# Kernel optimization log

Hardware: AMD Instinct MI355X
Metric: run time of the kernel (lower is better)

The kernel has to match this reference:

```python
"""Hybrid parallel-branch backbone for a flow-matching generator over latent tokens.

Runs DEPTH layers of one trunk. Each layer is a single adaLN-modulated mixer sub-layer.
Three softmax token mixers run in parallel on the same normalised input:
  A: grouped-query attention with per-head QK RMS-norm and 2-D axial rotary positions,
  B: multi-head latent attention (low-rank compressed KV, decoupled 2-D rotary key),
  C: differential attention (difference of two softmax maps, learned lambda, per-head subln).
Each branch output is multiplied by its own SiLU gate path, projected to D_MODEL,
merged by per-channel sigmoid gates, and passed through one output projection.
Context tokens are an un-noised prefix that shares all layer weights, is modulated by
c_ctx, and reads only context keys; latent queries read all context keys plus all
latent keys in one softmax.

Inputs:  x (BATCH, SEQ, D_MODEL), c (BATCH, D_MODEL), ctx (BATCH, CTX_LEN, D_MODEL),
         c_ctx (D_MODEL,), per-layer parameters stacked on a leading DEPTH axis.
Output:  latent stream (BATCH, SEQ, D_MODEL).
"""
import math
import jax
import jax.numpy as jnp
from jax import lax
import numpy as np

D_MODEL = 2048
BATCH = 4
SEQ = 4096
DEPTH = 4

GRID_W = 64
CTX_LEN = 256
Q_BLOCK = 128
ROPE_THETA = 10000.0
EPS = 1e-6

HEAD_DIM = 128
BRANCH_WIDTH = 1024
N_BRANCHES = 3
GQA_HEADS = 8
GQA_KV_HEADS = 2
GQA_GROUP = GQA_HEADS // GQA_KV_HEADS
MLA_HEADS = 8
MLA_NOPE = 128
MLA_ROPE = 64
MLA_V = 128
MLA_KV_RANK = 512
DIFF_HEADS = 8
DIFF_QK = 64
DIFF_V = 128

IN_SIZES = (
    GQA_HEADS * HEAD_DIM,
    GQA_KV_HEADS * HEAD_DIM,
    GQA_KV_HEADS * HEAD_DIM,
    MLA_HEADS * (MLA_NOPE + MLA_ROPE),
    MLA_KV_RANK,
    MLA_ROPE,
    DIFF_HEADS * 2 * DIFF_QK,
    DIFF_HEADS * 2 * DIFF_QK,
    DIFF_HEADS * DIFF_V,
    N_BRANCHES * BRANCH_WIDTH,
    N_BRANCHES * D_MODEL,
)
IN_COLS = sum(IN_SIZES)


def rms_norm(x, w):
    x32 = x.astype(jnp.float32)
    y = x32 * lax.rsqrt(jnp.mean(jnp.square(x32), axis=-1, keepdims=True) + EPS)
    return (y * w.astype(jnp.float32)).astype(x.dtype)


def axial_rope_tables(pos_row, pos_col, rot_dim):
    axis_dim = rot_dim // 2
    inv_freq = ROPE_THETA ** (-jnp.arange(0, axis_dim, 2, dtype=jnp.float32) / axis_dim)
    ang_r = pos_row[:, None] * inv_freq
    ang_c = pos_col[:, None] * inv_freq
    ang = jnp.concatenate([ang_r, ang_r, ang_c, ang_c], axis=-1)
    return jnp.cos(ang), jnp.sin(ang)


def rotate_half(x):
    x1, x2 = jnp.split(x, 2, axis=-1)
    return jnp.concatenate([-x2, x1], axis=-1)


def apply_axial_rope(x, tab):
    cos, sin = tab
    shape = (cos.shape[0],) + (1,) * (x.ndim - 3) + (cos.shape[1],)
    cos = cos.reshape(shape).astype(x.dtype)
    sin = sin.reshape(shape).astype(x.dtype)
    xr, xc = jnp.split(x, 2, axis=-1)
    rot = jnp.concatenate([rotate_half(xr), rotate_half(xc)], axis=-1)
    return x * cos + rot * sin


def attn_probs(q, k):
    s = jnp.einsum('bqhgd,bkhd->bhgqk', q.astype(jnp.float32), k.astype(jnp.float32))
    return jax.nn.softmax(s * (q.shape[-1] ** -0.5), axis=-1)


def attn_apply(p, v):
    return jnp.einsum('bhgqk,bkhd->bqhgd', p.astype(v.dtype), v)


def sweep_query_blocks(fn, qs):
    b, n = qs[0].shape[:2]
    nblk = n // Q_BLOCK
    to_blocks = lambda a: jnp.moveaxis(a.reshape((b, nblk, Q_BLOCK) + a.shape[2:]), 1, 0)
    from_blocks = lambda a: jnp.moveaxis(a, 0, 1).reshape((b, n) + a.shape[3:])
    out = lax.map(fn, tuple(to_blocks(q) for q in qs))
    return jax.tree_util.tree_map(from_blocks, out)


def stream_qkv(h, p, tabs):
    b, n, _ = h.shape
    splits = [int(i) for i in np.cumsum(IN_SIZES)[:-1]]
    (gq, gk, gv, mq, mckv, mkr, dq, dk, dv, gate_in, merge_in) = jnp.split(h @ p['w_in'], splits, axis=-1)
    gq = rms_norm(gq.reshape(b, n, GQA_KV_HEADS, GQA_GROUP, HEAD_DIM), p['gqa_q_norm'])
    gk = rms_norm(gk.reshape(b, n, GQA_KV_HEADS, HEAD_DIM), p['gqa_k_norm'])
    gv = gv.reshape(b, n, GQA_KV_HEADS, HEAD_DIM)
    mq = mq.reshape(b, n, MLA_HEADS, 1, MLA_NOPE + MLA_ROPE)
    mq_nope = rms_norm(mq[..., :MLA_NOPE], p['mla_q_nope_norm'])
    mq_rope = rms_norm(mq[..., MLA_NOPE:], p['mla_q_rope_norm'])
    c_kv = rms_norm(mckv, p['mla_kv_norm'])
    mk_nope = rms_norm((c_kv @ p['mla_w_uk']).reshape(b, n, MLA_HEADS, MLA_NOPE), p['mla_k_nope_norm'])
    mv = (c_kv @ p['mla_w_uv']).reshape(b, n, MLA_HEADS, MLA_V)
    mk_rope = rms_norm(mkr, p['mla_k_rope_norm'])[:, :, None, :]
    dq = rms_norm(dq.reshape(b, n, DIFF_HEADS, 2, DIFF_QK), p['diff_q_norm'])
    dk = rms_norm(dk.reshape(b, n, DIFF_HEADS, 2, DIFF_QK), p['diff_k_norm'])
    dv = dv.reshape(b, n, DIFF_HEADS, DIFF_V)
    if tabs is not None:
        gq = apply_axial_rope(gq, tabs[HEAD_DIM])
        gk = apply_axial_rope(gk, tabs[HEAD_DIM])
        mq_rope = apply_axial_rope(mq_rope, tabs[MLA_ROPE])
        mk_rope = apply_axial_rope(mk_rope, tabs[MLA_ROPE])
        dq = apply_axial_rope(dq, tabs[DIFF_QK])
        dk = apply_axial_rope(dk, tabs[DIFF_QK])
    mq = jnp.concatenate([mq_nope, mq_rope], axis=-1)
    mk = jnp.concatenate([mk_nope, jnp.broadcast_to(mk_rope, (b, n, MLA_HEADS, MLA_ROPE))], axis=-1)
    queries = (gq, mq, dq[:, :, :, 0:1, :], dq[:, :, :, 1:2, :])
    kv = (gk, gv, mk, mv, dk[:, :, :, 0, :], dk[:, :, :, 1, :], dv)
    return queries, kv, gate_in, merge_in


def attend_all(queries, kv, lam):
    gq, mq, dq1, dq2 = queries
    gk, gv, mk, mv, dk1, dk2, dv = kv
    o_a = attn_apply(attn_probs(gq, gk), gv)
    o_b = attn_apply(attn_probs(mq, mk), mv)
    o_c = attn_apply(attn_probs(dq1, dk1) - lam * attn_probs(dq2, dk2), dv)
    return o_a, o_b, o_c


def merge_branches(outs, gate_in, merge_in, p, lam_init):
    o_a, o_b, o_c = outs
    b, n = gate_in.shape[:2]
    o_c = rms_norm(o_c.reshape(b, n, DIFF_HEADS, DIFF_V), p['diff_subln']) * (1.0 - lam_init)
    branches = (o_a.reshape(b, n, BRANCH_WIDTH), o_b.reshape(b, n, BRANCH_WIDTH), o_c.reshape(b, n, BRANCH_WIDTH))
    g = jnp.split(jax.nn.silu(gate_in), N_BRANCHES, axis=-1)
    m = jnp.split(jax.nn.sigmoid(merge_in + p['b_merge']), N_BRANCHES, axis=-1)
    y = (m[0] * ((branches[0] * g[0]) @ p['w_br_gqa'])
         + m[1] * ((branches[1] * g[1]) @ p['w_br_mla'])
         + m[2] * ((branches[2] * g[2]) @ p['w_br_diff']))
    return y @ p['w_out']


def setup_inputs(seed: int = 0) -> dict:
    key = jax.random.key(seed)
    ks = jax.random.split(key, 32)
    counter = iter(range(32))

    def nrm(shape, scale):
        return jax.random.normal(ks[next(counter)], shape, jnp.float32) * scale

    def gain(dim):
        return 1.0 + nrm((DEPTH, dim), 0.02)

    L = DEPTH
    return {
        'x': nrm((BATCH, SEQ, D_MODEL), 1.0),
        'c': nrm((BATCH, D_MODEL), 1.0),
        'ctx': nrm((BATCH, CTX_LEN, D_MODEL), 1.0),
        'c_ctx': nrm((D_MODEL,), 1.0),
        'norm_w': gain(D_MODEL),
        'w_ada': nrm((L, D_MODEL, 3 * D_MODEL), 0.5 * D_MODEL ** -0.5),
        'b_ada': nrm((L, 3 * D_MODEL), 0.01),
        'w_in': nrm((L, D_MODEL, IN_COLS), D_MODEL ** -0.5),
        'b_merge': nrm((L, N_BRANCHES * D_MODEL), 0.01),
        'gqa_q_norm': gain(HEAD_DIM),
        'gqa_k_norm': gain(HEAD_DIM),
        'mla_q_nope_norm': gain(MLA_NOPE),
        'mla_q_rope_norm': gain(MLA_ROPE),
        'mla_kv_norm': gain(MLA_KV_RANK),
        'mla_w_uk': nrm((L, MLA_KV_RANK, MLA_HEADS * MLA_NOPE), MLA_KV_RANK ** -0.5),
        'mla_w_uv': nrm((L, MLA_KV_RANK, MLA_HEADS * MLA_V), MLA_KV_RANK ** -0.5),
        'mla_k_nope_norm': gain(MLA_NOPE),
        'mla_k_rope_norm': gain(MLA_ROPE),
        'diff_q_norm': gain(DIFF_QK),
        'diff_k_norm': gain(DIFF_QK),
        'diff_lambda_q1': nrm((L, DIFF_QK), 0.1),
        'diff_lambda_k1': nrm((L, DIFF_QK), 0.1),
        'diff_lambda_q2': nrm((L, DIFF_QK), 0.1),
        'diff_lambda_k2': nrm((L, DIFF_QK), 0.1),
        'diff_subln': gain(DIFF_V),
        'w_br_gqa': nrm((L, BRANCH_WIDTH, D_MODEL), BRANCH_WIDTH ** -0.5),
        'w_br_mla': nrm((L, BRANCH_WIDTH, D_MODEL), BRANCH_WIDTH ** -0.5),
        'w_br_diff': nrm((L, BRANCH_WIDTH, D_MODEL), BRANCH_WIDTH ** -0.5),
        'w_out': nrm((L, D_MODEL, D_MODEL), D_MODEL ** -0.5),
    }


def reference(x, c, ctx, c_ctx, norm_w, w_ada, b_ada, w_in, b_merge,
              gqa_q_norm, gqa_k_norm,
              mla_q_nope_norm, mla_q_rope_norm, mla_kv_norm, mla_w_uk, mla_w_uv,
              mla_k_nope_norm, mla_k_rope_norm,
              diff_q_norm, diff_k_norm, diff_lambda_q1, diff_lambda_k1,
              diff_lambda_q2, diff_lambda_k2, diff_subln,
              w_br_gqa, w_br_mla, w_br_diff, w_out):
    n = x.shape[1]
    rows = n // GRID_W
    pos_row = jnp.repeat(jnp.arange(rows, dtype=jnp.float32), GRID_W)
    pos_col = jnp.tile(jnp.arange(GRID_W, dtype=jnp.float32), rows)
    tabs = {d: axial_rope_tables(pos_row, pos_col, d) for d in (HEAD_DIM, MLA_ROPE, DIFF_QK)}

    silu_c = jax.nn.silu(c)
    silu_cc = jax.nn.silu(c_ctx)
    for l in range(DEPTH):
        p = dict(
            w_in=w_in[l], b_merge=b_merge[l],
            gqa_q_norm=gqa_q_norm[l], gqa_k_norm=gqa_k_norm[l],
            mla_q_nope_norm=mla_q_nope_norm[l], mla_q_rope_norm=mla_q_rope_norm[l],
            mla_kv_norm=mla_kv_norm[l], mla_w_uk=mla_w_uk[l], mla_w_uv=mla_w_uv[l],
            mla_k_nope_norm=mla_k_nope_norm[l], mla_k_rope_norm=mla_k_rope_norm[l],
            diff_q_norm=diff_q_norm[l], diff_k_norm=diff_k_norm[l], diff_subln=diff_subln[l],
            w_br_gqa=w_br_gqa[l], w_br_mla=w_br_mla[l], w_br_diff=w_br_diff[l], w_out=w_out[l],
        )
        shift, scale, gate = jnp.split(silu_c @ w_ada[l] + b_ada[l], 3, axis=-1)
        shift_c, scale_c, gate_c = jnp.split(silu_cc @ w_ada[l] + b_ada[l], 3, axis=-1)
        h_lat = rms_norm(x, norm_w[l]) * (1.0 + scale[:, None, :]) + shift[:, None, :]
        h_ctx = rms_norm(ctx, norm_w[l]) * (1.0 + scale_c) + shift_c

        q_lat, kv_lat, gate_lat, merge_lat = stream_qkv(h_lat, p, tabs)
        q_ctx, kv_ctx, gate_ctx, merge_ctx = stream_qkv(h_ctx, p, None)

        lam_init = 0.8 - 0.6 * math.exp(-0.3 * l)
        lam = (jnp.exp(jnp.sum(diff_lambda_q1[l].astype(jnp.float32) * diff_lambda_k1[l].astype(jnp.float32)))
               - jnp.exp(jnp.sum(diff_lambda_q2[l].astype(jnp.float32) * diff_lambda_k2[l].astype(jnp.float32)))
               + lam_init)

        kv_all = tuple(jnp.concatenate([kc, kl], axis=1) for kc, kl in zip(kv_ctx, kv_lat))
        o_lat = sweep_query_blocks(lambda qb: attend_all(qb, kv_all, lam), q_lat)
        out_lat = merge_branches(o_lat, gate_lat, merge_lat, p, lam_init)
        if l < DEPTH - 1:
            o_ctx = attend_all(q_ctx, kv_ctx, lam)
            out_ctx = merge_branches(o_ctx, gate_ctx, merge_ctx, p, lam_init)
            ctx = ctx + gate_c * out_ctx
        x = x + gate[:, None, :] * out_lat
    return x
```

## Files before the change

### kernel.hip

```cpp
#include <hip/hip_runtime.h>
#include <hip/hip_cooperative_groups.h>
#include <cstdio>
#include <cstdint>
namespace cg = cooperative_groups;

#ifndef MK_MASK
#define MK_MASK 127
#endif
#ifndef MK_ATYPE
#define MK_ATYPE 7
#endif
#ifndef MK_G1T
#define MK_G1T 127
#endif
#ifndef ATT_SD_A
#define ATT_SD_A 2
#endif
#ifndef ATT_SD_B
#define ATT_SD_B 1
#endif
#ifndef ATT_SD_C
#define ATT_SD_C 2
#endif
#ifndef ATT_DBL_B
#define ATT_DBL_B true
#endif
#ifndef ATT_DBL
#define ATT_DBL false
#endif
#ifndef QKT_GRP
#define QKT_GRP 0
#endif
#ifndef MK_COOP
#define MK_COOP 1
#endif

#define LAS __attribute__((address_space(3)))
typedef unsigned short bf16_t;
typedef short bf16x8 __attribute__((ext_vector_type(8)));
typedef short s16x4 __attribute__((ext_vector_type(4)));
typedef float f32x4 __attribute__((ext_vector_type(4)));
typedef float f32x16 __attribute__((ext_vector_type(16)));
typedef unsigned u32x4 __attribute__((ext_vector_type(4)));
typedef unsigned u32x2 __attribute__((ext_vector_type(2)));

constexpr int DM = 2048, NBATCH = 4, SEQ = 4096, CTXL = 256, DEPTH = 4;
constexpr int MLAT = NBATCH * SEQ, MCTX = NBATCH * CTXL, MTOT = MLAT + MCTX;
constexpr int INC = 15936, NIN = 16128;
constexpr float EPS = 1e-6f;
#ifndef MK_REP_ST
#define MK_REP_ST -1
#endif
constexpr int PPL = 6 + (MK_REP_ST >= 0 ? 1 : 0);
constexpr int NPH = 1 + PPL * DEPTH;

constexpr size_t alignup(size_t x) { return (x + 255) / 256 * 256; }
constexpr size_t WS_MOD = 0;
constexpr size_t WS_TC64 = WS_MOD + alignup((size_t)DEPTH * 5 * 6144 * 4);
constexpr size_t WS_TS64 = WS_TC64 + 4096, WS_TC128 = WS_TS64 + 4096, WS_TS128 = WS_TC128 + 8192;
constexpr size_t WS_LAM = WS_TS128 + 8192;
constexpr size_t WS_BAR = WS_LAM + 256;
constexpr size_t WS_WIN = WS_BAR + 16384;
constexpr size_t WS_WUP = WS_WIN + (size_t)DEPTH * NIN * DM * 2;
constexpr size_t WS_WBR = WS_WUP + (size_t)DEPTH * 2048 * 512 * 2;
constexpr size_t WS_WOUT = WS_WBR + (size_t)DEPTH * 2048 * 3072 * 2;
constexpr size_t WS_H = WS_WOUT + (size_t)DEPTH * 2048 * 2048 * 2;
constexpr size_t WS_QA = WS_H + (size_t)MTOT * 2048 * 2;
constexpr size_t WS_KA = WS_QA + (size_t)MTOT * 1024 * 2;
constexpr size_t WS_VA = WS_KA + (size_t)MTOT * 256 * 2;
constexpr size_t WS_QB = WS_VA + (size_t)MTOT * 256 * 2;
constexpr size_t WS_KB = WS_QB + (size_t)MTOT * 1536 * 2;
constexpr size_t WS_CKV = WS_KB + (size_t)MTOT * 1536 * 2;
constexpr size_t WS_VB = WS_CKV + (size_t)MTOT * 512 * 2;
constexpr size_t WS_QC = WS_VB + (size_t)MTOT * 1024 * 2;
constexpr size_t WS_KC = WS_QC + (size_t)MTOT * 1024 * 2;
constexpr size_t WS_VC = WS_KC + (size_t)MTOT * 1024 * 2;
constexpr size_t WS_GATE = WS_VC + (size_t)MTOT * 1024 * 2;
constexpr size_t WS_MRG = WS_GATE + (size_t)MTOT * 3072 * 2;
constexpr size_t WS_BR = WS_MRG + (size_t)MTOT * 6144 * 2;
constexpr size_t WS_Y = WS_BR + (size_t)MTOT * 3072 * 2;
constexpr size_t WS_SS = WS_Y + (size_t)MTOT * 2048 * 2;
constexpr size_t WS_CTXW = WS_SS + (size_t)MTOT * 8 * 4;
constexpr size_t WS_SCR = WS_CTXW + (size_t)MCTX * DM * 4;
constexpr size_t WS_END = WS_SCR + (size_t)256 * 64 * 512 * 4;

constexpr int RING_BYTES = 131072, XCH_OFF = RING_BYTES, LDS_BYTES = 147456;

__device__ __forceinline__ float bf2f(unsigned h) { return __uint_as_float(h << 16); }
__device__ __forceinline__ unsigned cvt_pk_bf16(float lo, float hi) { unsigned r; asm volatile("v_cvt_pk_bf16_f32 %0, %1, %2" : "=v"(r) : "v"(lo), "v"(hi)); return r; }
__device__ __forceinline__ float wave_sum(float v) {
#pragma unroll
    for (int o = 1; o < 64; o <<= 1) v += __shfl_xor(v, o);
    return v;
}
__device__ __forceinline__ float sigm_f(float x) { return __builtin_amdgcn_rcpf(1.f + __builtin_amdgcn_exp2f(-1.4426950408889634f * x)); }
__device__ __forceinline__ float silu_f(float x) { return x * sigm_f(x); }
__device__ __forceinline__ unsigned cvt_pk_bf16_safe(float lo, float hi) { unsigned r; asm volatile("s_nop 1\n\tv_cvt_pk_bf16_f32 %0, %1, %2" : "=v"(r) : "v"(lo), "v"(hi)); return r; }
__device__ __forceinline__ void store8_safe(bf16_t* p, f32x4 a, f32x4 b) {
    u32x4 w; w.x = cvt_pk_bf16_safe(a[0], a[1]); w.y = cvt_pk_bf16_safe(a[2], a[3]); w.z = cvt_pk_bf16_safe(b[0], b[1]); w.w = cvt_pk_bf16_safe(b[2], b[3]);
    *(u32x4*)p = w;
}
__device__ __forceinline__ void store8(bf16_t* p, f32x4 a, f32x4 b) {
    u32x4 w; w.x = cvt_pk_bf16(a[0], a[1]); w.y = cvt_pk_bf16(a[2], a[3]); w.z = cvt_pk_bf16(b[0], b[1]); w.w = cvt_pk_bf16(b[2], b[3]);
    *(u32x4*)p = w;
}

namespace pg8 {
constexpr int BM = 256, BK = 64, HALF = 128, HTB = HALF * BK * 2, NXCD = 8, WGM = 8;
__host__ __device__ __forceinline__ int lds_byte(int r, int c) { const int st = (r >> 4) * 2 + (c >> 5), rr = r & 15, cc = c & 31, ob = rr * 64 + cc * 2; return st * 1024 + (ob ^ (((ob >> 9) & 1) << 5)); }
__host__ __device__ __forceinline__ void stage_rc(int b, int& R, int& C) { const int st = b / 1024, sb = b % 1024, swz = sb ^ (((sb >> 9) & 1) << 5); R = (st >> 1) * 16 + swz / 64; C = (st & 1) * 32 + (swz % 64) / 2; }
__host__ __device__ __forceinline__ int perm32(int rho) { const int n = rho >> 4, i = rho & 15; return 8 * (i >> 2) + 4 * n + (i & 3); }

struct Unit { int pm, pn; };
struct Gemm { const bf16_t* A; const bf16_t* Bt; int M, N, K; };
struct StaticOrder {
    int nM, nN, nwg, G, c;
    __device__ void init(int M, int N, int G_, int c_) { nM = M / BM; nN = N / BM; nwg = nM * nN; G = G_; c = c_; }
    __device__ bool next(int i, Unit& u) const {
        const long L = (long)i * G + c; if (L >= nwg) return false;
        int wgid = (int)L; { const int q = nwg / NXCD, r = nwg % NXCD, xcd = wgid % NXCD, off = wgid / NXCD; wgid = (xcd < r ? xcd * (q + 1) : r * (q + 1) + (xcd - r) * q) + off; }
        const int nig = WGM * nN, gid = wgid / nig, fm = gid * WGM, gsz = (nM - fm) < WGM ? (nM - fm) : WGM;
        u.pm = fm + ((wgid % nig) % gsz); u.pn = (wgid % nig) / gsz; return true;
    }
};

template <class Epi>
__device__ __forceinline__ void gemm_phase(LAS unsigned char* lds, const Gemm g, const StaticOrder& S, const Epi& E, const int tid) {
    const int wid = __builtin_amdgcn_readfirstlane(tid >> 6), lane = tid & 63, wr = wid >> 2, wc = wid & 3, fr = lane & 15, fq = lane >> 4;
    const int K = g.K, nt = K / BK;
    unsigned voffA[2], voffB[2];
#pragma unroll
    for (int i = 0; i < 2; ++i) { int R, C; stage_rc(tid * 16 + i * 8192, R, C); const int Rb = (R & ~31) + perm32(R & 31);
        voffA[i] = (unsigned)(R * K + C) * 2u; voffB[i] = (unsigned)(Rb * K + C) * 2u; }
    const size_t kstep = (size_t)(BK * 2);
    const size_t hstep = (size_t)HALF * K * 2;
    const size_t tstep = 2 * hstep;
    const unsigned ldsw = (unsigned)wid * 1024u;
    const int aoff = lds_byte(wr * 64 + fr, fq * 8), boff = lds_byte(wc * 32 + fr, fq * 8);
#define PG8_SA(b, h) (((b) * 2 + (h)) * HTB)
#define PG8_SB(b, h) ((4 + (b) * 2 + (h)) * HTB)
#define PG8_STAGE(bufoff, gbase, voff) do { _Pragma("unroll") for (int _i = 0; _i < 2; ++_i) \
        __builtin_amdgcn_global_load_lds((const unsigned*)((const char*)(gbase) + (voff)[_i]), (LAS unsigned*)(lds + (bufoff) + ldsw + _i * 8192), 16, 0, 0); } while (0)
#define PG8_LDA(dst, b, h) do { _Pragma("unroll") for (int m = 0; m < 4; ++m) _Pragma("unroll") for (int k = 0; k < 2; ++k) dst[m][k] = *(const LAS bf16x8*)(lds + PG8_SA(b, h) + aoff + m * 2048 + k * 1024); } while (0)
#define PG8_LDB(dst, b, h) do { _Pragma("unroll") for (int n = 0; n < 2; ++n) _Pragma("unroll") for (int k = 0; k < 2; ++k) dst[n][k] = *(const LAS bf16x8*)(lds + PG8_SB(b, h) + boff + n * 2048 + k * 1024); } while (0)
#define PG8_MMA(ai, bj, At, Bt) do { __builtin_amdgcn_s_setprio(1); _Pragma("unroll") for (int m = 0; m < 4; ++m) _Pragma("unroll") for (int n = 0; n < 2; ++n) _Pragma("unroll") for (int k = 0; k < 2; ++k) \
        acc[ai][bj][m][n] = __builtin_amdgcn_mfma_f32_16x16x32_bf16(Bt[n][k], At[m][k], acc[ai][bj][m][n], 0, 0, 0); __builtin_amdgcn_s_setprio(0); } while (0)
#define PG8_WAIT_V(n) asm volatile("s_waitcnt vmcnt(" #n ")" ::: "memory")
#define PG8_WAIT_L(n) asm volatile("s_waitcnt lgkmcnt(" #n ")" ::: "memory")
#define PG8_BAR __builtin_amdgcn_s_barrier()
#define PG8_SCHED __builtin_amdgcn_sched_barrier(0)
    Unit cur, nxt; int ui = 0;
    if (!S.next(0, cur)) return;
    f32x4 acc[2][2][4][2];
#pragma unroll
    for (int a = 0; a < 2; ++a)
#pragma unroll
        for (int b = 0; b < 2; ++b)
#pragma unroll
            for (int m = 0; m < 4; ++m)
#pragma unroll
                for (int n = 0; n < 2; ++n) acc[a][b][m][n] = (f32x4){0.f, 0.f, 0.f, 0.f};
    bf16x8 At[4][2], B0[2][2], B1[2][2];
    const char* cA = (const char*)g.A + (size_t)cur.pm * tstep; const char* cB = (const char*)g.Bt + (size_t)cur.pn * tstep;
    PG8_STAGE(PG8_SB(0, 0), cB, voffB); PG8_STAGE(PG8_SB(0, 1), cB + hstep, voffB); PG8_STAGE(PG8_SA(0, 0), cA, voffA); PG8_STAGE(PG8_SA(0, 1), cA + hstep, voffA);
    if (wr == 1) PG8_BAR;
    PG8_WAIT_V(2); PG8_BAR;
    PG8_STAGE(PG8_SB(1, 0), cB + kstep, voffB); PG8_STAGE(PG8_SA(1, 0), cA + kstep, voffA); PG8_STAGE(PG8_SB(1, 1), cB + hstep + kstep, voffB);
    PG8_WAIT_V(6); PG8_BAR;
    for (;;) {
        const bool has_next = S.next(ui + 1, nxt);
        const char* nA = has_next ? (const char*)g.A + (size_t)nxt.pm * tstep : cA; const char* nB = has_next ? (const char*)g.Bt + (size_t)nxt.pn * tstep : cB;
        for (int t = 0; t < nt; t += 2) {
            const bool last = (t == nt - 2);
            const char* a1 = cA + (size_t)(t + 1) * kstep;
            const char* a2 = last ? nA : cA + (size_t)(t + 2) * kstep; const char* b2 = last ? nB : cB + (size_t)(t + 2) * kstep;
            const char* a3 = a2 + kstep; const char* b3 = b2 + kstep;
            if constexpr (Epi::MID) { if (t == 16 || t == 32) { int fr_ = fr, fq_ = fq, wr_ = wr, wc_ = wc;
                asm volatile("" : "+v"(fr_), "+v"(fq_)); asm volatile("" : "+s"(wr_), "+s"(wc_));
                E.mid(acc, cur, t >> 4, wr_, wc_, fr_, fq_); PG8_WAIT_V(0); PG8_SCHED; } }
            PG8_LDB(B0, 0, 0); PG8_LDB(B1, 0, 1); PG8_SCHED; PG8_LDA(At, 0, 0); PG8_STAGE(PG8_SA(1, 1), a1 + hstep, voffA);
            PG8_WAIT_V(8); PG8_WAIT_L(0); PG8_BAR; PG8_MMA(0, 0, At, B0); PG8_MMA(0, 1, At, B1); PG8_BAR; PG8_SCHED;
            PG8_LDA(At, 0, 1); PG8_STAGE(PG8_SB(0, 0), b2, voffB); PG8_STAGE(PG8_SB(0, 1), b2 + hstep, voffB); PG8_STAGE(PG8_SA(0, 0), a2, voffA);
            PG8_WAIT_V(8); PG8_WAIT_L(0); PG8_BAR; PG8_MMA(1, 0, At, B0); PG8_MMA(1, 1, At, B1); PG8_BAR; PG8_SCHED;
            PG8_LDB(B0, 1, 0); PG8_LDB(B1, 1, 1); PG8_SCHED; PG8_LDA(At, 1, 0); PG8_STAGE(PG8_SA(0, 1), a2 + hstep, voffA);
            PG8_WAIT_V(8); PG8_WAIT_L(0); PG8_BAR; PG8_MMA(0, 0, At, B0); PG8_MMA(0, 1, At, B1); PG8_BAR; PG8_SCHED;
            PG8_LDA(At, 1, 1); PG8_STAGE(PG8_SB(1, 0), b3, voffB); PG8_STAGE(PG8_SB(1, 1), b3 + hstep, voffB); PG8_STAGE(PG8_SA(1, 0), a3, voffA);
            PG8_WAIT_V(8); PG8_WAIT_L(0); PG8_BAR; PG8_MMA(1, 0, At, B0); PG8_MMA(1, 1, At, B1); PG8_BAR; PG8_SCHED;
        }
        if (wr == 0) PG8_BAR;
        { int fr_ = fr, fq_ = fq, wr_ = wr, wc_ = wc, wid_ = wid;
          asm volatile("" : "+v"(fr_), "+v"(fq_)); asm volatile("" : "+s"(wr_), "+s"(wc_), "+s"(wid_));
          E(acc, cur, wr_, wc_, fr_, fq_, wid_); }
        if (!has_next) break;
#pragma unroll
        for (int a = 0; a < 2; ++a)
#pragma unroll
            for (int b = 0; b < 2; ++b)
#pragma unroll
                for (int m = 0; m < 4; ++m)
#pragma unroll
                    for (int n = 0; n < 2; ++n) acc[a][b][m][n] = (f32x4){0.f, 0.f, 0.f, 0.f};
        cur = nxt; cA = nA; cB = nB; ++ui;
        if (wr == 1) PG8_BAR;
    }
    PG8_WAIT_V(0);
    PG8_BAR;
#undef PG8_SA
#undef PG8_SB
#undef PG8_STAGE
#undef PG8_LDA
#undef PG8_LDB
#undef PG8_MMA
#undef PG8_WAIT_V
#undef PG8_WAIT_L
#undef PG8_BAR
#undef PG8_SCHED
}
}
using pg8::Unit;

__device__ __forceinline__ int in_src_col(int n) {
    const int tile = n >> 8, s = n & 255, bj = s >> 7, wc = (s >> 5) & 3, c = s & 31;
    const int d128 = 64 * (wc & 1) + 32 * bj + c, g128 = wc >> 1;
    const int d64 = 32 * (c >> 4) + 16 * bj + (c & 15), g64 = wc;
    if (tile < 4) return (tile * 2 + g128) * 128 + d128;
    if (tile == 4) return 1024 + g128 * 128 + d128;
    if (tile == 5) return 1280 + s;
    if (tile < 10) return 1536 + ((tile - 6) * 2 + g128) * 192 + d128;
    if (tile < 12) return 1536 + ((tile - 10) * 4 + g64) * 192 + 128 + d64;
    if (tile < 14) return 3072 + (tile - 12) * 256 + s;
    if (tile == 14) return g64 == 0 ? 3584 + d64 : -1;
    if (tile < 19) return 3648 + ((tile - 15) * 4 + g64) * 64 + d64;
    if (tile < 23) return 4672 + ((tile - 19) * 4 + g64) * 64 + d64;
    if (tile < 27) return 5696 + (tile - 23) * 256 + s;
    if (tile < 39) return 6720 + (tile - 27) * 256 + s;
    return 9792 + (tile - 39) * 256 + s;
}
__device__ __forceinline__ int up_src_col(int n) {
    if (n >= 1024) return n;
    const int tile = n >> 8, s = n & 255, bj = s >> 7, wc = (s >> 5) & 3, c = s & 31;
    return (tile * 2 + (wc >> 1)) * 128 + 64 * (wc & 1) + 32 * bj + c;
}

template <int GS>
__device__ __forceinline__ void norm_rope_store(const f32x4 (&acc)[2][2][4][2], int pm, int wr, int wc, int fr, int fq, int wid,
                                                const float* __restrict__ w, const float* __restrict__ tcos, const float* __restrict__ tsin, bool rope,
                                                const float (&pre)[2][4], bf16_t* __restrict__ dst, int ld, int gbase, int ncopies, int copystride, LAS float* xch) {
    const int dbase = (GS == 128) ? 64 * (wc & 1) + 8 * fq : 32 * (fq >> 1) + 8 * (fq & 1);
    const int bjs = (GS == 128) ? 32 : 16;
    const int axis = (GS == 128) ? (wc & 1) : (fq >> 1);
    const int i0 = (GS == 128) ? 8 * fq : 8 * (fq & 1);
    constexpr int NF = (GS == 128) ? 32 : 16;
    const int wavebase = gbase + ((GS == 128) ? 64 * (wc & 1) : 0) + 8 * fq;
    float ssq[2][4];
#pragma unroll
    for (int ai = 0; ai < 2; ++ai)
#pragma unroll
        for (int m = 0; m < 4; ++m) {
            float s = 0.f;
#pragma unroll
            for (int bj = 0; bj < 2; ++bj)
#pragma unroll
                for (int n = 0; n < 2; ++n)
#pragma unroll
                    for (int j = 0; j < 4; ++j) { const float v = acc[ai][bj][m][n][j] * pre[ai][m]; s += v * v; }
            s += __shfl_xor(s, 16); s += __shfl_xor(s, 32);
            ssq[ai][m] = s;
        }
    if constexpr (GS == 128) {
        if (fq == 0) {
#pragma unroll
// ... 452 lines not shown
#define XB_TOP      3328
#define XB_TOPGEN   3392
#define XCD_BAR_WORDS 3456
#define XB_SPIN_CAP (1u << 18)

__device__ __forceinline__ unsigned xb_ld(unsigned* p)              { return __hip_atomic_load(p, __ATOMIC_RELAXED, __HIP_MEMORY_SCOPE_AGENT); }
__device__ __forceinline__ unsigned xb_add(unsigned* p, unsigned v) { return __hip_atomic_fetch_add(p, v, __ATOMIC_RELAXED, __HIP_MEMORY_SCOPE_AGENT); }
__device__ __forceinline__ unsigned xb_xcc_id() { return (unsigned)__builtin_amdgcn_s_getreg((3 << 11) | 20) & 0xFu; }
#define XB_SPIN(cond, bar) do { unsigned _sp = 0; while (cond) { __builtin_amdgcn_s_sleep(1); \
    if ((++_sp & 255u) == 0u) { if (xb_ld(&(bar)[XB_TMO])) break; if (_sp > XB_SPIN_CAP) { atomicAdd(&(bar)[XB_TMO], 1u); break; } } } } while (0)

struct XcdBarrier {
    unsigned* bar; unsigned x;
    volatile LAS unsigned* st;
};

__device__ __forceinline__ XcdBarrier xcd_barrier_post(unsigned* bar, volatile LAS unsigned* st) {
    XcdBarrier b; b.bar = bar; b.x = xb_xcc_id(); b.st = st;
    if (threadIdx.x == 0) (void)xb_add(&bar[XB_XCNT(b.x)], 1u);
    return b;
}
__device__ __forceinline__ void xcd_barrier_complete(unsigned* bar, unsigned x, unsigned& nloc, unsigned& nx) {
    const unsigned G = gridDim.x * gridDim.y * gridDim.z;
    unsigned sum, cnt, mine, sp = 0u;
    for (;;) {
        sum = 0u; cnt = 0u; mine = 0u;
#pragma unroll
        for (unsigned j = 0; j < 16; ++j) { const unsigned c = xb_ld(&bar[XB_XCNT(j)]); sum += c; cnt += (c > 0u) ? 1u : 0u; mine = (j == x) ? c : mine; }
        if (sum == G) break;
        __builtin_amdgcn_s_sleep(1);
        if ((++sp & 255u) == 0u) { if (xb_ld(&bar[XB_TMO])) break; if (sp > XB_SPIN_CAP) { atomicAdd(&bar[XB_TMO], 1u); break; } }
    }
    nloc = mine > 0u ? mine : 1u; nx = cnt > 0u ? cnt : 1u;
}

__device__ __forceinline__ void xcd_barrier(const XcdBarrier& b) {
    asm volatile("s_waitcnt vmcnt(0)" ::: "memory");
    __syncthreads();
    if (threadIdx.x == 0) {
        unsigned* bar = b.bar;
        __builtin_amdgcn_s_waitcnt(0);
        unsigned nloc = b.st[0], nx = b.st[1];
        if (nloc == 0u) { xcd_barrier_complete(bar, b.x, nloc, nx); b.st[0] = nloc; b.st[1] = nx; }
        const unsigned old = xb_add(&bar[XB_XSUB(b.x)], 1u);
        const unsigned gen = old / nloc;
        if (old + 1u == (gen + 1u) * nloc) {
            __builtin_amdgcn_fence(__ATOMIC_RELEASE, "agent");
            asm volatile("s_waitcnt vmcnt(0)" ::: "memory");
            const unsigned og = xb_add(&bar[XB_TOP], 1u);
            const unsigned tg = og / nx;
            if (og + 1u == (tg + 1u) * nx) xb_add(&bar[XB_TOPGEN], 1u);
            else XB_SPIN(xb_ld(&bar[XB_TOPGEN]) == tg, bar);
            __builtin_amdgcn_fence(__ATOMIC_ACQUIRE, "agent");
            xb_add(&bar[XB_XGEN(b.x)], 1u);
            asm volatile("s_waitcnt vmcnt(0)" ::: "memory");
        } else {
            XB_SPIN(xb_ld(&bar[XB_XGEN(b.x)]) == gen, bar);
            __builtin_amdgcn_fence(__ATOMIC_ACQUIRE, "agent");
            asm volatile("s_waitcnt vmcnt(0)" ::: "memory");
        }
    }
    __syncthreads();
}

struct Args { const float* in[29]; float* out; unsigned char* ws; int ph_lo, ph_hi, coop, pad; };

__global__ void __launch_bounds__(512, 2) mega_fwd(Args args) {
    extern __shared__ __attribute__((aligned(16))) unsigned char lds_raw[];
    LAS unsigned char* lds = (LAS unsigned char*)lds_raw;
    const int G = gridDim.x, bx = blockIdx.x;
    const int vcu = (G % 8 == 0) ? (bx % 8) * (G / 8) + bx / 8 : bx;
    unsigned char* ws = args.ws;
    float* MOD = (float*)(ws + WS_MOD);
    float* TC64 = (float*)(ws + WS_TC64); float* TS64 = (float*)(ws + WS_TS64); float* TC128 = (float*)(ws + WS_TC128); float* TS128 = (float*)(ws + WS_TS128);
    float* LAM = (float*)(ws + WS_LAM);
    bf16_t* WIN = (bf16_t*)(ws + WS_WIN); bf16_t* WUP = (bf16_t*)(ws + WS_WUP); bf16_t* WBR = (bf16_t*)(ws + WS_WBR); bf16_t* WOUT = (bf16_t*)(ws + WS_WOUT);
    bf16_t* H = (bf16_t*)(ws + WS_H); bf16_t* QA = (bf16_t*)(ws + WS_QA); bf16_t* KA = (bf16_t*)(ws + WS_KA); bf16_t* VA = (bf16_t*)(ws + WS_VA);
    bf16_t* QB = (bf16_t*)(ws + WS_QB); bf16_t* KB = (bf16_t*)(ws + WS_KB); bf16_t* CKV = (bf16_t*)(ws + WS_CKV); bf16_t* VB = (bf16_t*)(ws + WS_VB);
    bf16_t* QC = (bf16_t*)(ws + WS_QC); bf16_t* KC = (bf16_t*)(ws + WS_KC); bf16_t* VC = (bf16_t*)(ws + WS_VC);
    bf16_t* GATE = (bf16_t*)(ws + WS_GATE); bf16_t* MRG = (bf16_t*)(ws + WS_MRG); bf16_t* BR = (bf16_t*)(ws + WS_BR); bf16_t* Y = (bf16_t*)(ws + WS_Y);
    float* SS = (float*)(ws + WS_SS); float* CTXW = (float*)(ws + WS_CTXW); float* SCR = (float*)(ws + WS_SCR);
    LAS float* xch = (LAS float*)(lds + XCH_OFF);
    volatile LAS unsigned* bst = (volatile LAS unsigned*)(lds + XCH_OFF + 4096);
    if (threadIdx.x < 2) bst[threadIdx.x] = 0u;
    __syncthreads();
    XcdBarrier bar = xcd_barrier_post((unsigned*)(ws + WS_BAR), bst);

    for (int ph = args.ph_lo; ph < args.ph_hi; ++ph) {
        int tid = threadIdx.x; asm volatile("" : "+v"(tid));
        const int lane = tid & 63, wave = __builtin_amdgcn_readfirstlane(tid >> 6);
        if (ph == 0 && (MK_MASK & 1)) {
            {
                LAS float* sc = (LAS float*)lds;
                LAS float* red = (LAS float*)(lds + 65536);
                for (int i = tid; i < 5 * DM; i += 512) { const float v = i < 4 * DM ? args.in[1][i] : args.in[3][i - 4 * DM]; sc[i] = silu_f(v); }
                __syncthreads();
                for (int it = bx; it < DEPTH * 96; it += G) {
                    const int l = it / 96, n0 = (it % 96) * 64;
                    const float* W = args.in[5] + (size_t)l * DM * 6144 + n0 + lane;
                    float a0 = 0.f, a1 = 0.f, a2 = 0.f, a3 = 0.f, a4 = 0.f;
                    const int kb = wave * 256;
#pragma unroll 8
                    for (int k = 0; k < 256; ++k) { const float wv = W[(size_t)(kb + k) * 6144];
                        a0 += sc[kb + k] * wv; a1 += sc[DM + kb + k] * wv; a2 += sc[2 * DM + kb + k] * wv; a3 += sc[3 * DM + kb + k] * wv; a4 += sc[4 * DM + kb + k] * wv; }
                    red[(wave * 5 + 0) * 64 + lane] = a0; red[(wave * 5 + 1) * 64 + lane] = a1; red[(wave * 5 + 2) * 64 + lane] = a2; red[(wave * 5 + 3) * 64 + lane] = a3; red[(wave * 5 + 4) * 64 + lane] = a4;
                    __syncthreads();
                    if (tid < 320) { const int i = tid >> 6; float s = 0.f;
                        for (int w8 = 0; w8 < 8; ++w8) s += red[(w8 * 5 + i) * 64 + lane];
                        MOD[((size_t)l * 5 + i) * 6144 + n0 + lane] = s + args.in[6][(size_t)l * 6144 + n0 + lane]; }
                    __syncthreads();
                }
            }
            if (bx == 1 % G) {
                for (int i = tid; i < 64 * 16; i += 512) { const int pos = i >> 4, f = i & 15; const float ang = (float)pos * INVF32[f]; float s, c; sincos_d((double)ang, s, c); TC64[i] = c; TS64[i] = s; }
                for (int i = tid; i < 64 * 32; i += 512) { const int pos = i >> 5, f = i & 31; const float ang = (float)pos * INVF64[f]; float s, c; sincos_d((double)ang, s, c); TC128[i] = c; TS128[i] = s; }
            }
            if (bx == 2 % G && tid < DEPTH) {
                const int l = tid;
                float s1 = 0.f, s2 = 0.f;
                for (int i = 0; i < 64; ++i) { s1 += args.in[20][l * 64 + i] * args.in[21][l * 64 + i]; s2 += args.in[22][l * 64 + i] * args.in[23][l * 64 + i]; }
                const float lam_init = 0.8f - 0.6f * expf(-0.3f * (float)l);
                LAM[l * 4 + 0] = expf(s1) - expf(s2) + lam_init;
                const float mAq = absmax_n(args.in[9] + l * 128, 128), mAk = absmax_n(args.in[10] + l * 128, 128);
                const float mBqn = absmax_n(args.in[11] + l * 128, 128), mBqr = absmax_n(args.in[12] + l * 64, 64), mBkn = absmax_n(args.in[16] + l * 128, 128), mBkr = absmax_n(args.in[17] + l * 64, 64);
                const float mCq = absmax_n(args.in[18] + l * 64, 64), mCk = absmax_n(args.in[19] + l * 64, 64);
                const float L2E = 1.4426950408889634f;
                LAM[l * 4 + 1] = -(sqrtf(128.f) * mAq * mAk) * L2E;
                LAM[l * 4 + 2] = -(sqrtf(128.f * mBqn * mBqn + 64.f * mBqr * mBqr) * sqrtf(128.f * mBkn * mBkn + 64.f * mBkr * mBkr) * 0.07216878364870323f) * L2E;
                LAM[l * 4 + 3] = -(8.f * mCq * mCk) * L2E;
            }
            __syncthreads();
            {
                LAS float* scr = (LAS float*)(lds + wave * 16640);
                const int gw = vcu * 8 + wave, NGW = G * 8;
                constexpr int I_IN = 32 * (NIN / 64), I_UP = 8 * 32, I_BR = 3 * 16 * 32, I_OUT = 32 * 32, I_L = I_IN + I_UP + I_BR + I_OUT;
                const int n4 = (lane & 15) * 4;
                for (int it = gw; it < DEPTH * I_L; it += NGW) {
                    const int l = it / I_L; int r = it % I_L;
                    if (r < I_IN) { const int nb = r % (NIN / 64), kb = r / (NIN / 64); const int n0 = nb * 64;
                        transpose_item(args.in[7] + (size_t)l * DM * INC, INC, kb * 64, in_src_col(n0 + n4), nullptr, WIN + (size_t)l * NIN * DM, DM, n0, 0, scr, lane); continue; }
                    r -= I_IN;
                    if (r < I_UP) { const int nb = r % 32, kb = r / 32; const int n0 = nb * 64; const int sc_ = up_src_col(n0 + n4);
                        const float* W = (sc_ < 1024 ? args.in[14] : args.in[15]) + (size_t)l * 512 * 1024;
                        transpose_item(W, 1024, kb * 64, sc_ & 1023, args.in[13] + l * 512, WUP + (size_t)l * 2048 * 512, 512, n0, 0, scr, lane); continue; }
                    r -= I_UP;
                    if (r < I_BR) { const int br = r / (16 * 32), r2 = r % (16 * 32); const int nb = r2 % 32, kb = r2 / 32; const int n0 = nb * 64;
                        transpose_item(args.in[25 + br] + (size_t)l * 1024 * DM, DM, kb * 64, n0 + n4, nullptr, WBR + (size_t)l * 2048 * 3072, 3072, n0, br * 1024, scr, lane); continue; }
                    r -= I_BR;
                    { const int nb = r % 32, kb = r / 32; const int n0 = nb * 64;
                      transpose_item(args.in[28] + (size_t)l * DM * DM, DM, kb * 64, n0 + n4, nullptr, WOUT + (size_t)l * DM * DM, DM, n0, 0, scr, lane); }
                }
            }
        } else {
            const int l = (ph - 1) / PPL, st_ = (ph - 1) % PPL, st = (MK_REP_ST >= 0 && st_ > MK_REP_ST) ? st_ - 1 : st_;
            const float* xsrc = (l == 0) ? args.in[0] : args.out;
            const float* csrc = (l == 0) ? args.in[2] : CTXW;
            const float* modl = MOD + (size_t)l * 5 * 6144;
            const int Mrows = (l == DEPTH - 1) ? MLAT : MTOT;
            if (st == 0 && (MK_MASK & 2)) {
                const float* nw = args.in[4] + (size_t)l * DM;
                for (int row = bx * 8 + wave; row < MTOT; row += G * 8) {
                    const bool lat = row < MLAT; const int mi = lat ? (row >> 12) : 4;
                    const f32x4* xr = (const f32x4*)(lat ? xsrc + (size_t)row * DM : csrc + (size_t)(row - MLAT) * DM) + lane;
                    f32x4 v[8]; float s = 0.f;
#pragma unroll
                    for (int j = 0; j < 8; ++j) { v[j] = xr[64 * j]; s += (v[j][0] * v[j][0] + v[j][1] * v[j][1]) + (v[j][2] * v[j][2] + v[j][3] * v[j][3]); }
                    const float rinv = rsqrtf(wave_sum(s) * (1.f / DM) + EPS);
                    const f32x4* sh = (const f32x4*)(modl + mi * 6144) + lane; const f32x4* scl = (const f32x4*)(modl + mi * 6144 + DM) + lane; const f32x4* nwp = (const f32x4*)nw + lane;
                    u32x2* o8 = (u32x2*)(H + (size_t)row * DM) + lane;
#pragma unroll
                    for (int j = 0; j < 8; ++j) { const f32x4 y = v[j] * rinv * nwp[64 * j] * (scl[64 * j] + 1.f) + sh[64 * j];
                        u32x2 w; w.x = cvt_pk_bf16(y[0], y[1]); w.y = cvt_pk_bf16(y[2], y[3]); o8[64 * j] = w; }
                }
            } else if (st == 1 && (MK_MASK & 4)) {
                pg8::Gemm g{H, WIN + (size_t)l * NIN * DM, MTOT, NIN, DM}; pg8::StaticOrder S; S.init(MTOT, NIN, G, bx);
                EpiIn E{QA, KA, VA, QB, KB, CKV, QC, KC, VC, GATE, MRG, SS,
                        args.in[9] + l * 128, args.in[10] + l * 128, args.in[11] + l * 128, args.in[12] + l * 64, args.in[17] + l * 64, args.in[18] + l * 64, args.in[19] + l * 64,
                        args.in[8] + (size_t)l * 6144, TC64, TS64, TC128, TS128, xch};
                pg8::gemm_phase<EpiIn>(lds, g, S, E, tid);
            } else if (st == 2 && (MK_MASK & 8)) {
                pg8::Gemm g{CKV, WUP + (size_t)l * 2048 * 512, MTOT, 2048, 512}; pg8::StaticOrder S; S.init(MTOT, 2048, G, bx);
                EpiUp E{KB, VB, SS, args.in[16] + l * 128, xch};
                pg8::gemm_phase<EpiUp>(lds, g, S, E, tid);
            } else if (st == 3 && (MK_MASK & 16)) {
                AttnBufs T{QA, KA, VA, QB, KB, VB, QC, KC, VC, GATE, BR, SCR, LAM + l * 4, args.in[24] + l * 128, 0.8f - 0.6f * expf(-0.3f * (float)l)};
                const int nctx = (l < DEPTH - 1) ? 96 : 0;
                for (int k = 0;; ++k) {
                    int type, b, h, qrow0, NT;
                    if (G == 256) {
                        if (k < 6) { const int id = (k & 1) * 256 + vcu; type = k >> 1; b = id >> 7; h = (id >> 4) & 7; qrow0 = b * SEQ + (id & 15) * 256; NT = 68; }
                        else if (k == 6 && bx < nctx) { type = bx >> 5; b = (bx >> 3) & 3; h = bx & 7; qrow0 = MLAT + b * CTXL; NT = 4; }
                        else break;
                    } else {
                        const int it = bx + k * G; if (it >= 1536 + nctx) break;
                        if (it < 1536) { const int id = it & 511; type = it >> 9; b = id >> 7; h = (id >> 4) & 7; qrow0 = b * SEQ + (id & 15) * 256; NT = 68; }
                        else { const int c = it - 1536; type = c >> 5; b = (c >> 3) & 3; h = c & 7; qrow0 = MLAT + b * CTXL; NT = 4; }
                    }
                    attn_item(T, type, b, h, qrow0, NT, (LAS char*)lds, tid);
                }
                __syncthreads();
            } else if (st == 4 && (MK_MASK & 32)) {
                pg8::Gemm g{BR, WBR + (size_t)l * 2048 * 3072, Mrows, 2048, 3072}; pg8::StaticOrder S; S.init(Mrows, 2048, G, bx);
                EpiBr E{MRG, Y};
                pg8::gemm_phase<EpiBr>(lds, g, S, E, tid);
            } else if (MK_MASK & 64) {
                pg8::Gemm g{Y, WOUT + (size_t)l * DM * DM, Mrows, DM, DM}; pg8::StaticOrder S; S.init(Mrows, DM, G, bx);
                EpiOut E{xsrc, csrc, args.out, CTXW, modl};
                pg8::gemm_phase<EpiOut>(lds, g, S, E, tid);
            }
        }
        if (ph + 1 < args.ph_hi) { if (args.coop) { if (ph == 0) cg::this_grid().sync(); else xcd_barrier(bar); } }
    }
}

extern "C" void kernel_launch(void* const* d_in, const int* in_sizes, int n_in, void* d_out, int out_size, void* d_ws, size_t ws_size, hipStream_t stream) {
    static int grid = 0;
    if (grid == 0) {
        if (n_in != 29 || in_sizes[0] != MLAT * DM || out_size != MLAT * DM || ws_size < WS_END) {
            fprintf(stderr, "kernel_launch: unexpected shapes: n_in %d in0 %d out %d ws %zu (need %zu)\n", n_in, n_in > 0 ? in_sizes[0] : -1, out_size, ws_size, (size_t)WS_END); grid = -1; return; }
        int dev = 0, cus = 0, per_cu = 0;
        if (hipGetDevice(&dev) != hipSuccess || hipDeviceGetAttribute(&cus, hipDeviceAttributeMultiprocessorCount, dev) != hipSuccess) { grid = -1; return; }
        if (hipFuncSetAttribute((const void*)mega_fwd, hipFuncAttributeMaxDynamicSharedMemorySize, LDS_BYTES) != hipSuccess) { fprintf(stderr, "kernel_launch: hipFuncSetAttribute failed\n"); grid = -1; return; }
        if (hipOccupancyMaxActiveBlocksPerMultiprocessor(&per_cu, (const void*)mega_fwd, 512, LDS_BYTES) != hipSuccess || per_cu < 1) { fprintf(stderr, "kernel_launch: occupancy query gives %d\n", per_cu); per_cu = 1; }
        (void)hipGetLastError();
        grid = cus * 1;
    }
    if (grid < 0) return;
    Args a{};
    for (int i = 0; i < 29; ++i) a.in[i] = (const float*)d_in[i];
    a.out = (float*)d_out; a.ws = (unsigned char*)d_ws;
#if MK_COOP
    if (hipMemsetAsync((char*)d_ws + WS_BAR, 0, 16384, stream) != hipSuccess) { fprintf(stderr, "kernel_launch: memset of the barrier words failed\n"); return; }
    a.ph_lo = 0; a.ph_hi = NPH; a.coop = 1;
    void* kargs[] = {&a};
    hipError_t e = hipLaunchCooperativeKernel((const void*)mega_fwd, dim3(grid), dim3(512), kargs, LDS_BYTES, stream);
    if (e != hipSuccess) fprintf(stderr, "kernel_launch: cooperative launch failed: %s (grid %d)\n", hipGetErrorString(e), grid);
#else
    for (int ph = 0; ph < NPH; ++ph) {
        a.ph_lo = ph; a.ph_hi = ph + 1; a.coop = 0;
        hipLaunchKernelGGL(mega_fwd, dim3(grid), dim3(512), LDS_BYTES, stream, a);
    }
    const hipError_t le = hipPeekAtLastError();
    if (le != hipSuccess) fprintf(stderr, "kernel_launch: launch failed: %s\n", hipGetErrorName(le));
#endif
}
```

Baseline: 11.76 ms.

## Merge branch-merge and output GEMM phases with per-row-block counters instead of grid barrier

Fuses the two final GEMM phases of each layer (branch projection and output projection) into one phase. The grid-wide barrier between them is replaced by per-M-block atomic completion counters. Each workgroup publishes its finished branch-GEMM tiles, and output-GEMM tiles spin-wait only on their own row block. The small context row blocks are assigned statically to the first 64 workgroups. The aim is to remove one grid barrier per layer and the tail idle time. In exchange it adds spin-wait overhead and a timeout-based fallback that could read incomplete data, and the merged path is only enabled when the grid has 256 workgroups in cooperative mode.

```diff
diff --git a/kernel.hip b/kernel.hip
--- a/kernel.hip
+++ b/kernel.hip
@@ -51,7 +51,7 @@
 #ifndef MK_REP_ST
 #define MK_REP_ST -1
 #endif
-constexpr int PPL = 6 + (MK_REP_ST >= 0 ? 1 : 0);
+constexpr int PPL = 5;
 constexpr int NPH = 1 + PPL * DEPTH;
 
 constexpr size_t alignup(size_t x) { return (x + 255) / 256 * 256; }
@@ -60,7 +60,9 @@
 constexpr size_t WS_TS64 = WS_TC64 + 4096, WS_TC128 = WS_TS64 + 4096, WS_TS128 = WS_TC128 + 8192;
 constexpr size_t WS_LAM = WS_TS128 + 8192;
 constexpr size_t WS_BAR = WS_LAM + 256;
-constexpr size_t WS_WIN = WS_BAR + 16384;
+constexpr size_t WS_CNT = WS_BAR + 16384;
+constexpr size_t CNT_BYTES = (size_t)DEPTH * 68 * 256;
+constexpr size_t WS_WIN = WS_CNT + CNT_BYTES;
 constexpr size_t WS_WUP = WS_WIN + (size_t)DEPTH * NIN * DM * 2;
 constexpr size_t WS_WBR = WS_WUP + (size_t)DEPTH * 2048 * 512 * 2;
 constexpr size_t WS_WOUT = WS_WBR + (size_t)DEPTH * 2048 * 3072 * 2;
@@ -114,9 +116,11 @@
 struct Unit { int pm, pn; };
 struct Gemm { const bf16_t* A; const bf16_t* Bt; int M, N, K; };
 struct StaticOrder {
-    int nM, nN, nwg, G, c;
-    __device__ void init(int M, int N, int G_, int c_) { nM = M / BM; nN = N / BM; nwg = nM * nN; G = G_; c = c_; }
+    int nM, nN, nwg, G, c, fixed, fpm, fpn;
+    __device__ void init(int M, int N, int G_, int c_) { nM = M / BM; nN = N / BM; nwg = nM * nN; G = G_; c = c_; fixed = 0; fpm = 0; fpn = 0; }
+    __device__ void init_one(int pm, int pn) { nM = 1; nN = 1; nwg = 1; G = 1; c = 0; fixed = 1; fpm = pm; fpn = pn; }
     __device__ bool next(int i, Unit& u) const {
+        if (fixed) { if (i > 0) return false; u.pm = fpm; u.pn = fpn; return true; }
         const long L = (long)i * G + c; if (L >= nwg) return false;
         int wgid = (int)L; { const int q = nwg / NXCD, r = nwg % NXCD, xcd = wgid % NXCD, off = wgid / NXCD; wgid = (xcd < r ? xcd * (q + 1) : r * (q + 1) + (xcd - r) * q) + off; }
         const int nig = WGM * nN, gid = wgid / nig, fm = gid * WGM, gsz = (nM - fm) < WGM ? (nM - fm) : WGM;
@@ -875,7 +879,7 @@
                 }
             }
         } else {
-            const int l = (ph - 1) / PPL, st_ = (ph - 1) % PPL, st = (MK_REP_ST >= 0 && st_ > MK_REP_ST) ? st_ - 1 : st_;
+            const int l = (ph - 1) / PPL, st = (ph - 1) % PPL;
             const float* xsrc = (l == 0) ? args.in[0] : args.out;
             const float* csrc = (l == 0) ? args.in[2] : CTXW;
             const float* modl = MOD + (size_t)l * 5 * 6144;
@@ -922,14 +926,42 @@
                     attn_item(T, type, b, h, qrow0, NT, (LAS char*)lds, tid);
                 }
                 __syncthreads();
-            } else if (st == 4 && (MK_MASK & 32)) {
-                pg8::Gemm g{BR, WBR + (size_t)l * 2048 * 3072, Mrows, 2048, 3072}; pg8::StaticOrder S; S.init(Mrows, 2048, G, bx);
-                EpiBr E{MRG, Y};
-                pg8::gemm_phase<EpiBr>(lds, g, S, E, tid);
-            } else if (MK_MASK & 64) {
-                pg8::Gemm g{Y, WOUT + (size_t)l * DM * DM, Mrows, DM, DM}; pg8::StaticOrder S; S.init(Mrows, DM, G, bx);
-                EpiOut E{xsrc, csrc, args.out, CTXW, modl};
-                pg8::gemm_phase<EpiOut>(lds, g, S, E, tid);
+            } else {
+                unsigned* CNT = (unsigned*)(ws + WS_CNT) + (size_t)l * 68 * 64;
+                const bool merged = (G == 256) && args.coop;
+                const bool ctxl = l < DEPTH - 1;
+                pg8::Gemm g3{BR, WBR + (size_t)l * 2048 * 3072, Mrows, 2048, 3072}; EpiBr E3{MRG, Y};
+                pg8::Gemm g4{Y, WOUT + (size_t)l * DM * DM, Mrows, DM, DM}; EpiOut E4{xsrc, csrc, args.out, CTXW, modl};
+                for (int part = 0; part < 2; ++part) {
+                    pg8::StaticOrder S;
+                    if (!merged) { if (part) break; S.init(Mrows, 2048, G, bx); }
+                    else if (part == 0) S.init(MLAT, 2048, G, bx);
+                    else { if (!(ctxl && bx < 32)) break; S.init_one(64 + (bx >> 3), bx & 7); }
+                    { int t2 = threadIdx.x; asm volatile("" : "+v"(t2)); pg8::gemm_phase<EpiBr>(lds, g3, S, E3, t2); }
+                    if (merged && threadIdx.x == 0) {
+                        __builtin_amdgcn_fence(__ATOMIC_RELEASE, "agent");
+                        asm volatile("s_waitcnt vmcnt(0)" ::: "memory");
+                        pg8::Unit u; for (int i = 0; S.next(i, u); ++i) __hip_atomic_fetch_add(&CNT[u.pm * 64], 1u, __ATOMIC_RELAXED, __HIP_MEMORY_SCOPE_AGENT);
+                    }
+                }
+                if (!merged && args.coop) xcd_barrier(bar);
+                for (int part = 0; part < 2; ++part) {
+                    pg8::StaticOrder S;
+                    if (!merged) { if (part) break; S.init(Mrows, DM, G, bx); }
+                    else if (part == 0) S.init(MLAT, DM, G, bx);
+                    else { if (!(ctxl && bx >= 32 && bx < 64)) break; S.init_one(64 + ((bx - 32) >> 3), bx & 7); }
+                    if (merged) {
+                        if (threadIdx.x == 0) {
+                            pg8::Unit u;
+                            for (int i = 0; S.next(i, u); ++i) { unsigned sp = 0;
+                                while (__hip_atomic_load(&CNT[u.pm * 64], __ATOMIC_RELAXED, __HIP_MEMORY_SCOPE_AGENT) < 8u) { __builtin_amdgcn_s_sleep(1); if (++sp > (1u << 22)) break; } }
+                            __builtin_amdgcn_fence(__ATOMIC_ACQUIRE, "agent");
+                            asm volatile("s_waitcnt vmcnt(0)" ::: "memory");
+                        }
+                        __syncthreads();
+                    }
+                    { int t2 = threadIdx.x; asm volatile("" : "+v"(t2)); pg8::gemm_phase<EpiOut>(lds, g4, S, E4, t2); }
+                }
             }
         }
         if (ph + 1 < args.ph_hi) { if (args.coop) { if (ph == 0) cg::this_grid().sync(); else xcd_barrier(bar); } }
@@ -953,7 +985,7 @@
     for (int i = 0; i < 29; ++i) a.in[i] = (const float*)d_in[i];
     a.out = (float*)d_out; a.ws = (unsigned char*)d_ws;
 #if MK_COOP
-    if (hipMemsetAsync((char*)d_ws + WS_BAR, 0, 16384, stream) != hipSuccess) { fprintf(stderr, "kernel_launch: memset of the barrier words failed\n"); return; }
+    if (hipMemsetAsync((char*)d_ws + WS_BAR, 0, 16384 + CNT_BYTES, stream) != hipSuccess) { fprintf(stderr, "kernel_launch: memset of the barrier words failed\n"); return; }
     a.ph_lo = 0; a.ph_hi = NPH; a.coop = 1;
     void* kargs[] = {&a};
     hipError_t e = hipLaunchCooperativeKernel((const void*)mega_fwd, dim3(grid), dim3(512), kargs, LDS_BYTES, stream);
```

Result: no change. 11.68 ms (-0.7%).
